# Performance work log

Measured on AMD Instinct MI355X. Metric: run time of the kernel, lower is better.

Reference implementation:

```python
import jax, jax.numpy as jnp
from jax import lax

D_MODEL = 1024
BATCH = 16
SEQ = 256
DEPTH = 2
DEC_BATCH = 8
DEC_SEQ = 2048
PAST_LEN = 256

GRID_W = 64
EPS = 1e-6
MLA_HEADS = 4
Q_LORA = 384
KV_LORA = 256
QK_NOPE = 128
QK_ROPE = 64
V_HEAD = 128
MLA_WIDTH = MLA_HEADS * V_HEAD
ROPE_BASE = 10000.0
Q_BLOCK = 128
LRU_WIDTH = 512
LRU_BLOCKS = 4
LRU_BLOCK = LRU_WIDTH // LRU_BLOCKS
CONV_W = 4
CONV_LEFT = 2
LRU_C = 8.0
IN_COLS = Q_LORA + KV_LORA + QK_ROPE + 2 * LRU_WIDTH
IN_SPLITS = (Q_LORA, Q_LORA + KV_LORA, Q_LORA + KV_LORA + QK_ROPE, Q_LORA + KV_LORA + QK_ROPE + LRU_WIDTH)
POOL_WINDOWS = (2, 4, 8, 16)
POOL_GROUP = D_MODEL // len(POOL_WINDOWS)
PEER_HEADS = 8
N_KEYS = 128
N_EXPERTS = N_KEYS * N_KEYS
PEER_DKEY = 256
PEER_TOPK = 16
PEER_CHUNK = 128


def rmsnorm(x, g):
    xf = x.astype(jnp.float32)
    y = xf * lax.rsqrt(jnp.mean(xf * xf, axis=-1, keepdims=True) + EPS)
    return (y * g.astype(jnp.float32)).astype(x.dtype)


def ada_params(cvec, w_mod, b_mod):
    m = jax.nn.silu(cvec) @ w_mod + b_mod
    return jnp.split(m[:, None, :], 6, axis=-1)


def axial_rope(n_tok):
    n_rows = n_tok // GRID_W
    rows = jnp.repeat(jnp.arange(n_rows, dtype=jnp.float32), GRID_W)
    cols = jnp.tile(jnp.arange(GRID_W, dtype=jnp.float32), n_rows)
    axis_dim = QK_ROPE // 2
    inv_freq = ROPE_BASE ** (-jnp.arange(0, axis_dim, 2, dtype=jnp.float32) / axis_dim)
    ang = jnp.concatenate([rows[:, None] * inv_freq, cols[:, None] * inv_freq], axis=-1)
    return jnp.cos(ang), jnp.sin(ang)


def apply_rope(x, cos, sin):
    xf = x.astype(jnp.float32)
    x1, x2 = xf[..., 0::2], xf[..., 1::2]
    rot = jnp.stack([x1 * cos - x2 * sin, x1 * sin + x2 * cos], axis=-1)
    return rot.reshape(x.shape).astype(x.dtype)


def mla_attention(q_nope, q_rope, k_nope, k_rope, v):
    B, Sq, H, _ = q_nope.shape
    nb = Sq // Q_BLOCK
    scale = (QK_NOPE + QK_ROPE) ** -0.5

    def to_blocks(t):
        return jnp.moveaxis(t.reshape(B, nb, Q_BLOCK, *t.shape[2:]), 1, 0)

    def one_block(qs):
        qn, qr = qs
        s = (jnp.einsum('bqhd,bkhd->bhqk', qn, k_nope).astype(jnp.float32)
             + jnp.einsum('bqhd,bkd->bhqk', qr, k_rope).astype(jnp.float32)) * scale
        p = jax.nn.softmax(s, axis=-1).astype(v.dtype)
        return jnp.einsum('bhqk,bkhd->bqhd', p, v)

    out = lax.map(one_block, (to_blocks(q_nope), to_blocks(q_rope)))
    return jnp.moveaxis(out, 0, 1).reshape(B, Sq, H * V_HEAD)


def depthwise_conv(x, w, b):
    S = x.shape[1]
    xp = jnp.pad(x, ((0, 0), (CONV_LEFT, CONV_W - 1 - CONV_LEFT), (0, 0)))
    y = xp[:, 0:S] * w[0]
    for k in range(1, CONV_W):
        y = y + xp[:, k:k + S] * w[k]
    return y + b


def rglru_coeffs(x, w_r, b_r, w_i, b_i, lam):
    B, S, _ = x.shape
    xf = x.astype(jnp.float32)
    xb = xf.reshape(B, S, LRU_BLOCKS, LRU_BLOCK)
    r = jax.nn.sigmoid(jnp.einsum('bsnc,ncd->bsnd', xb, w_r.astype(jnp.float32)).reshape(B, S, LRU_WIDTH) + b_r)
    i = jax.nn.sigmoid(jnp.einsum('bsnc,ncd->bsnd', xb, w_i.astype(jnp.float32)).reshape(B, S, LRU_WIDTH) + b_i)
    log_a = -LRU_C * r * jax.nn.softplus(-lam.astype(jnp.float32))
    a = jnp.exp(log_a)
    bx = jnp.sqrt(-jnp.expm1(2.0 * log_a)) * (i * xf)
    return a, bx


def linear_scan(a, bx, h0, reverse):
    def combine(l, r):
        a_l, b_l = l
        a_r, b_r = r
        return a_l * a_r, a_r * b_l + b_r
    A, Bc = lax.associative_scan(combine, (a, bx), axis=1, reverse=reverse)
    return A * h0[:, None, :] + Bc


def attn_lru_mixer(h, w_in, g_q, w_uq, g_kv, w_ukv, conv_w, conv_b, w_rg, b_rg, w_ig, b_ig, lam, w_o, ctx=None):
    B, S, _ = h.shape
    cq, ckv, krope, ux, ug = jnp.split(h @ w_in, IN_SPLITS, axis=-1)
    q = (rmsnorm(cq, g_q) @ w_uq).reshape(B, S, MLA_HEADS, QK_NOPE + QK_ROPE)
    q_nope, q_rope = q[..., :QK_NOPE], q[..., QK_NOPE:]
    ckv = rmsnorm(ckv, g_kv)
    if ctx is None:
        ckv_keys, krope_keys = ckv, krope
    else:
        ctx_ckv, ctx_krope, ctx_lru = ctx
        cos, sin = axial_rope(S)
        q_rope = apply_rope(q_rope, cos[:, None, :], sin[:, None, :])
        ckv_keys = jnp.concatenate([ctx_ckv.astype(ckv.dtype), ckv], axis=1)
        krope_keys = jnp.concatenate([ctx_krope.astype(krope.dtype), apply_rope(krope, cos, sin)], axis=1)
    Sk = ckv_keys.shape[1]
    kv = (ckv_keys @ w_ukv).reshape(B, Sk, MLA_HEADS, QK_NOPE + V_HEAD)
    attn = mla_attention(q_nope, q_rope, kv[..., :QK_NOPE], krope_keys, kv[..., QK_NOPE:])
    xc = depthwise_conv(ux, conv_w, conv_b)
    a_f, b_f = rglru_coeffs(xc, w_rg[0], b_rg[0], w_ig[0], b_ig[0], lam[0])
    a_b, b_b = rglru_coeffs(xc, w_rg[1], b_rg[1], w_ig[1], b_ig[1], lam[1])
    if ctx is None:
        h0_f = jnp.zeros((B, LRU_WIDTH), jnp.float32)
        h0_b = jnp.zeros((B, LRU_WIDTH), jnp.float32)
    else:
        h0_f = ctx_lru[:, 0].astype(jnp.float32)
        h0_b = ctx_lru[:, 1].astype(jnp.float32)
    h_f = linear_scan(a_f, b_f, h0_f, reverse=False)
    h_b = linear_scan(a_b, b_b, h0_b, reverse=True)
    rec = ((h_f + h_b) * jax.nn.gelu(ug.astype(jnp.float32))).astype(attn.dtype)
    out = jnp.concatenate([attn, rec], axis=-1) @ w_o
    if ctx is None:
        return out, (ckv, krope, jnp.stack([h_f[:, -1], h_b[:, 0]], axis=1))
    return out, None


def pool_mixer(h, w_pool, s_pool):
    B, S, _ = h.shape
    hf = h.astype(jnp.float32)
    cs = jnp.pad(jnp.cumsum(hf, axis=1), ((0, 0), (1, 0), (0, 0)))
    t = jnp.arange(S)
    outs = []
    for g, w in enumerate(POOL_WINDOWS):
        lo = jnp.clip(t - w // 2, 0, S)
        hi = jnp.clip(t + w - w // 2, 0, S)
        csg = cs[..., g * POOL_GROUP:(g + 1) * POOL_GROUP]
        mean = (csg[:, hi] - csg[:, lo]) / (hi - lo).astype(jnp.float32)[None, :, None]
        outs.append(mean - hf[..., g * POOL_GROUP:(g + 1) * POOL_GROUP])
    d = jnp.stack(outs, axis=2)
    y = jnp.einsum('bsgc,gcd->bsgd', d, w_pool.astype(jnp.float32)).reshape(B, S, D_MODEL)
    return (y * s_pool).astype(h.dtype)


def peer_ffn(h, w_q, sub_keys, u, v):
    B, S, D = h.shape
    xs = h.reshape((B * S) // PEER_CHUNK, PEER_CHUNK, D)
    half = PEER_DKEY // 2

    def chunk(xc):
        q = (xc @ w_q).reshape(PEER_CHUNK, PEER_HEADS, 2, half)
        s = jnp.einsum('thpc,hpnc->thpn', q, sub_keys).astype(jnp.float32)
        sv, si = lax.top_k(s, PEER_TOPK)
        cand = sv[..., 0, :, None] + sv[..., 1, None, :]
        cidx = si[..., 0, :, None] * N_KEYS + si[..., 1, None, :]
        fv, fi = lax.top_k(cand.reshape(PEER_CHUNK, PEER_HEADS, PEER_TOPK * PEER_TOPK), PEER_TOPK)
        eidx = jnp.take_along_axis(cidx.reshape(PEER_CHUNK, PEER_HEADS, PEER_TOPK * PEER_TOPK), fi, axis=-1)
        gates = jax.nn.softmax(fv, axis=-1)
        ue = jnp.take(u, eidx, axis=0)
        ve = jnp.take(v, eidx, axis=0)
        act = jax.nn.gelu(jnp.einsum('thkd,td->thk', ue, xc).astype(jnp.float32))
        return jnp.einsum('thk,thkd->td', (gates * act).astype(xc.dtype), ve)

    return lax.map(chunk, xs).reshape(B, S, D)


def setup_inputs(seed: int = 0) -> dict:
    key = jax.random.key(seed)
    ks = iter(jax.random.split(key, 64))

    def nrm(shape, s):
        return jax.random.normal(next(ks), shape, jnp.float32) * s

    def gain(n):
        return 1.0 + nrm((n,), 0.05)

    def lam_init():
        a_c = jax.random.uniform(next(ks), (2, LRU_WIDTH), jnp.float32, 0.9, 0.999)
        a = a_c ** (1.0 / LRU_C)
        return jnp.log(a) - jnp.log1p(-a)

    d_in = D_MODEL ** -0.5
    inp = {}
    inp['x_prompt'] = nrm((BATCH, SEQ, D_MODEL), 1.0)
    inp['x_sample'] = nrm((DEC_BATCH, DEC_SEQ, D_MODEL), 1.0)
    inp['cache_ckv_l0'] = nrm((DEC_BATCH, PAST_LEN, KV_LORA), 1.0)
    inp['cache_krope_l0'] = nrm((DEC_BATCH, PAST_LEN, QK_ROPE), 1.0)
    inp['state_lru_l0'] = nrm((DEC_BATCH, 2, LRU_WIDTH), 0.5)
    inp['c'] = nrm((DEC_BATCH, D_MODEL), 1.0)
    inp['c_ctx'] = nrm((D_MODEL,), 1.0)
    inp['w_mod_l0'] = nrm((D_MODEL, 6 * D_MODEL), 0.5 * d_in)
    inp['b_mod_l0'] = nrm((6 * D_MODEL,), 0.01)
    inp['w_mod_l1'] = nrm((D_MODEL, 6 * D_MODEL), 0.5 * d_in)
    inp['b_mod_l1'] = nrm((6 * D_MODEL,), 0.01)
    inp['g_mix_l0'] = gain(D_MODEL)
    inp['g_ffn_l0'] = gain(D_MODEL)
    inp['g_mix_l1'] = gain(D_MODEL)
    inp['g_ffn_l1'] = gain(D_MODEL)
    inp['w_in_l0'] = nrm((D_MODEL, IN_COLS), d_in)
    inp['g_q_l0'] = gain(Q_LORA)
    inp['w_uq_l0'] = nrm((Q_LORA, MLA_HEADS * (QK_NOPE + QK_ROPE)), Q_LORA ** -0.5)
    inp['g_kv_l0'] = gain(KV_LORA)
    inp['w_ukv_l0'] = nrm((KV_LORA, MLA_HEADS * (QK_NOPE + V_HEAD)), KV_LORA ** -0.5)
    inp['conv_w_l0'] = nrm((CONV_W, LRU_WIDTH), CONV_W ** -0.5)
    inp['conv_b_l0'] = nrm((LRU_WIDTH,), 0.01)
    inp['w_rg_l0'] = nrm((2, LRU_BLOCKS, LRU_BLOCK, LRU_BLOCK), LRU_BLOCK ** -0.5)
    inp['b_rg_l0'] = nrm((2, LRU_WIDTH), 0.01)
    inp['w_ig_l0'] = nrm((2, LRU_BLOCKS, LRU_BLOCK, LRU_BLOCK), LRU_BLOCK ** -0.5)
    inp['b_ig_l0'] = nrm((2, LRU_WIDTH), 0.01)
    inp['lam_l0'] = lam_init()
    inp['w_o_l0'] = nrm((MLA_WIDTH + LRU_WIDTH, D_MODEL), (MLA_WIDTH + LRU_WIDTH) ** -0.5)
    inp['w_pool_l1'] = nrm((len(POOL_WINDOWS), POOL_GROUP, POOL_GROUP), POOL_GROUP ** -0.5)
    inp['s_pool_l1'] = 1.0 + nrm((D_MODEL,), 0.1)
    for l in range(DEPTH):
        inp['peer_wq_l%d' % l] = nrm((D_MODEL, PEER_HEADS * PEER_DKEY), d_in)
        inp['peer_keys_l%d' % l] = nrm((PEER_HEADS, 2, N_KEYS, PEER_DKEY // 2), (PEER_DKEY // 2) ** -0.5)
        inp['peer_u_l%d' % l] = nrm((N_EXPERTS, D_MODEL), d_in)
        inp['peer_v_l%d' % l] = nrm((N_EXPERTS, D_MODEL), PEER_HEADS ** -0.5)
    inp['g_final'] = gain(D_MODEL)
    return inp


def reference(x_prompt, x_sample, cache_ckv_l0, cache_krope_l0, state_lru_l0, c, c_ctx,
              w_mod_l0, b_mod_l0, w_mod_l1, b_mod_l1,
              g_mix_l0, g_ffn_l0, g_mix_l1, g_ffn_l1,
              w_in_l0, g_q_l0, w_uq_l0, g_kv_l0, w_ukv_l0, conv_w_l0, conv_b_l0,
              w_rg_l0, b_rg_l0, w_ig_l0, b_ig_l0, lam_l0, w_o_l0,
              w_pool_l1, s_pool_l1,
              peer_wq_l0, peer_keys_l0, peer_u_l0, peer_v_l0,
# ... rest of the reference not shown
```

## Files before the change

### kernel.hip

```cpp
#include <hip/hip_runtime.h>
#include <hip/hip_cooperative_groups.h>
#include <cstdio>
#include <cstdint>
namespace cg = cooperative_groups;


typedef unsigned short bf16_t;
typedef unsigned char u8_t;
typedef float f32x16 __attribute__((ext_vector_type(16)));
typedef float f32x2 __attribute__((ext_vector_type(2)));
typedef unsigned u32x4 __attribute__((ext_vector_type(4)));
typedef float f32x4v __attribute__((ext_vector_type(4)));

#define T_TOK 20480
#define T_CTX 4096
#define R_KEYS 22528
#define NSTAGE 19
#define NTHR 512
#define NWV 8
#define LAS __attribute__((address_space(3)))

#define XB_TMO      128
#define XB_XCNT(j)  (256  + 64 * (j))
#define XB_XSUB(j)  (1280 + 64 * (j))
// ... 384 lines not shown
__device__ __forceinline__ void tr_item(const Params& p, int t) {
    if (t < NT_IN) { tr_tile(p.w_in, 1728, 1728, p.wt_in, 1024, (t % 16) * 64, (t / 16) * 64); return; } t -= NT_IN;
    if (t < NT_UQ) { tr_tile(p.w_uq, 768, 768, p.wt_uq, 384, (t % 6) * 64, (t / 6) * 64, 0.07216878364870322f * 1.4426950408889634f  ); return; } t -= NT_UQ;
    if (t < NT_UKV) {
        const int n0 = (t / 4) * 64, h = n0 >> 8, kv = (n0 >> 7) & 1, nn = kv * 512 + h * 128 + (n0 & 127);
        tr_tile(p.w_ukv, 1024, 1024, p.wt_ukv + ((ptrdiff_t)nn - n0) * 256, 256, (t % 4) * 64, n0); return; } t -= NT_UKV;
    if (t < NT_O) { tr_tile(p.w_o, 1024, 1024, p.wt_o, 1024, (t % 16) * 64, (t / 16) * 64); return; } t -= NT_O;
    if (t < NT_POOL) { const int g = t >> 4, tt = t & 15; tr_tile(p.w_pool + (size_t)g * 65536, 256, 256, p.wt_pool + (size_t)g * 65536, 256, (tt & 3) * 64, (tt >> 2) * 64); return; } t -= NT_POOL;
    if (t < NT_PQ) { tr_tile(p.peer_wq[0], 2048, 2048, p.wt_pq[0], 1024, (t % 16) * 64, (t / 16) * 64); return; } t -= NT_PQ;
    tr_tile(p.peer_wq[1], 2048, 2048, p.wt_pq[1], 1024, (t % 16) * 64, (t / 16) * 64);
}

__device__ void st_prologue(const Params& p) {
    const int tid = tidx(), lane = tid & 63, wid = tid >> 6;
    const int n_items = N_ADA + N_TR / 2 + N_CONV_ITEMS + N_FP8_ITEMS;
    for (int item = blockIdx.x; item < n_items; item += gridDim.x) {
        if (item < N_ADA) {
            float* svec = (float*)smem;
            float* red = (float*)(smem + 9 * 4096);
            __syncthreads();
            for (int i = tid; i < 9 * 1024; i += NTHR) { const int bc = i >> 10, k = i & 1023; const float cv = bc == 0 ? p.c_ctx[k] : p.c[(size_t)(bc - 1) * 1024 + k]; svec[i] = silu_(cv); }
            __syncthreads();
            const int cidx = item * 32 + (lane & 7) * 4, l = cidx / 6144, col = cidx % 6144, k0 = (wid * 8 + (lane >> 3)) * 16;
            const float* w = p.w_mod[l] + (size_t)k0 * 6144 + col;
            float acc[9][4];
#pragma unroll
            for (int b = 0; b < 9; ++b) { acc[b][0] = 0.f; acc[b][1] = 0.f; acc[b][2] = 0.f; acc[b][3] = 0.f; }
#pragma unroll 8
            for (int k = 0; k < 16; ++k) {
                const float4 wv = *(const float4*)(w + (size_t)k * 6144);
#pragma unroll
                for (int b = 0; b < 9; ++b) { const float sv = svec[b * 1024 + k0 + k]; acc[b][0] += wv.x * sv; acc[b][1] += wv.y * sv; acc[b][2] += wv.z * sv; acc[b][3] += wv.w * sv; }
            }
#pragma unroll
            for (int b = 0; b < 9; ++b)
#pragma unroll
                for (int j = 0; j < 4; ++j) { float v = acc[b][j]; v += __shfl_xor(v, 8); v += __shfl_xor(v, 16); v += __shfl_xor(v, 32); acc[b][j] = v; }
            if (lane < 8) {
#pragma unroll
                for (int b = 0; b < 9; ++b)
#pragma unroll
                    for (int j = 0; j < 4; ++j) red[(wid * 9 + b) * 32 + lane * 4 + j] = acc[b][j];
            }
            __syncthreads();
            for (int i = tid; i < 9 * 32; i += NTHR) {
                const int b = i >> 5, c = i & 31;
                const int ci = item * 32 + c, ll = ci / 6144, cc = ci % 6144;
                float v = 0.f;
#pragma unroll
                for (int w8 = 0; w8 < 8; ++w8) v += red[(w8 * 9 + b) * 32 + c];
                p.mod[(size_t)(ll * 9 + b) * 6144 + cc] = v + p.b_mod[ll][cc];
            }
        } else if (item < N_ADA + N_TR / 2) {
            tr_item(p, (item - N_ADA) * 2 + (tid >> 8));
        } else if (item < N_ADA + N_TR / 2 + N_CONV_ITEMS) {
            const int base = (item - N_ADA - N_TR / 2) * 4096;
            for (int i = tid; i < 4096; i += NTHR) { const int e = base + i; if (e < NE_TOTAL) conv_elem(p, e); }
        } else {
            const int row0 = ((item - N_ADA - N_TR / 2 - N_CONV_ITEMS) * NWV + wid) * 4;
            const int tb = row0 >> 14, er0 = row0 & 16383, l = tb >> 1;
            const float* src = ((tb & 1) ? p.peer_v[l] : p.peer_u[l]) + (size_t)er0 * 1024 + lane * 16;
            u8_t* dst = ((tb & 1) ? p.v8[l] : p.u8[l]) + (size_t)er0 * 512 + lane * 8;
            float* sc = ((tb & 1) ? p.sv[l] : p.su[l]) + er0;
            f32x4v f[4][4];
#pragma unroll
            for (int r = 0; r < 4; ++r)
#pragma unroll
                for (int j = 0; j < 4; ++j) f[r][j] = __builtin_nontemporal_load((const f32x4v*)(src + (size_t)r * 1024 + 4 * j));
#pragma unroll
            for (int r = 0; r < 4; ++r) {
                float am = 0.f, sq = 0.f;
#pragma unroll
                for (int j = 0; j < 4; ++j) {
                    am = fmaxf(fmaxf(am, fmaxf(fabsf(f[r][j][0]), fabsf(f[r][j][1]))), fmaxf(fabsf(f[r][j][2]), fabsf(f[r][j][3])));
                    sq += (f[r][j][0] * f[r][j][0] + f[r][j][1] * f[r][j][1]) + (f[r][j][2] * f[r][j][2] + f[r][j][3] * f[r][j][3]);
                }
                unsigned w[2]; float scale;
                if (tb & 1) {
                    sq = wave_sum(sq);
                    const float rms = sqrtf(sq * (1.f / 1024.f));
                    scale = rms > 0.f ? 0.3352f * rms : 1.f; const float inv = 1.f / scale;
#pragma unroll
                    for (int j = 0; j < 2; ++j) {
                        unsigned pk = 0u;
#pragma unroll
                        for (int i = 0; i < 8; ++i) {
                            const float x = f[r][2 * j + (i >> 2)][i & 3] * inv;
                            const int q = (int)fminf(fmaxf(rintf(x), -8.f), 7.f) + 8;
                            pk |= (unsigned)q << (8 * (i & 3) + 4 * (i >> 2));
                        }
                        w[j] = pk;
                    }
                } else {
                    sq = wave_sum(sq);
                    const float rms = sqrtf(sq * (1.f / 1024.f));
                    scale = rms > 0.f ? 0.3352f * rms : 1.f; const float inv = 1.f / scale;
#pragma unroll
                    for (int j = 0; j < 2; ++j) {
                        unsigned pk = 0u;
#pragma unroll
                        for (int i = 0; i < 8; ++i) {
                            const float x = f[r][2 * j + (i >> 2)][i & 3] * inv;
                            const int q = (int)fminf(fmaxf(rintf(x), -8.f), 7.f);
                            pk |= ((unsigned)q & 15u) << (4 * i);
                        }
                        w[j] = pk;
                    }
                }
                *(uint2*)(dst + (size_t)r * 512) = make_uint2(w[0], w[1]);
                if (lane == 0) sc[r] = scale;
            }
        }
    }
}

template <int FIRST>
__device__ void st_resnorm(const Params& p, int l) {
    const int lane = tidx() & 63, wid = tidx() >> 6, stride = gridDim.x * NWV;
    for (int T0 = blockIdx.x * NWV + wid; T0 < T_TOK; T0 += 2 * stride) {
        float4 xa[2][4]; uint4 xb[2][2]; uint4 ma[2][2];
#pragma unroll
        for (int u = 0; u < 2; ++u) {
            const int T = min(T0 + u * stride, T_TOK - 1);
            const uint4* mp = (const uint4*)(p.mix + (size_t)T * 1024 + lane * 16);
            if (FIRST) { const float* x0 = x_in_row(p, T) + lane * 16;
#pragma unroll
                for (int j = 0; j < 4; ++j) xa[u][j] = *(const float4*)(x0 + 4 * j); }
            else { const uint4* xp = (const uint4*)(p.xres + (size_t)T * 1024 + lane * 16); xb[u][0] = xp[0]; xb[u][1] = xp[1]; }
            ma[u][0] = mp[0]; ma[u][1] = mp[1];
        }
#pragma unroll
        for (int u = 0; u < 2; ++u) {
            const int T = T0 + u * stride;
            if (T < T_TOK) {
                const TokInfo ti = tokinfo(T);
                bf16_t* xr = p.xres + (size_t)T * 1024 + lane * 16;
                const float* gt = modv(p, l, ti.mi, 2) + lane * 16;
                float x0v[16];
                if (FIRST) {
#pragma unroll
                    for (int j = 0; j < 4; ++j) { x0v[4 * j] = xa[u][j].x; x0v[4 * j + 1] = xa[u][j].y; x0v[4 * j + 2] = xa[u][j].z; x0v[4 * j + 3] = xa[u][j].w; }
                } else { float t8[8]; unpack8(xb[u][0], t8);
#pragma unroll
                    for (int j = 0; j < 8; ++j) x0v[j] = t8[j];
                    unpack8(xb[u][1], t8);
#pragma unroll
                    for (int j = 0; j < 8; ++j) x0v[8 + j] = t8[j]; }
                float m[16]; { float t8[8]; unpack8(ma[u][0], t8);
#pragma unroll
                    for (int j = 0; j < 8; ++j) m[j] = t8[j];
                    unpack8(ma[u][1], t8);
#pragma unroll
                    for (int j = 0; j < 8; ++j) m[8 + j] = t8[j]; }
                float v[16]; float ss = 0.f;
#pragma unroll
                for (int j = 0; j < 4; ++j) {
                    float4 g = *(const float4*)(gt + 4 * j);
                    if (!FIRST) { const float4 sp = *(const float4*)(p.s_pool + lane * 16 + 4 * j); g.x *= sp.x; g.y *= sp.y; g.z *= sp.z; g.w *= sp.w; }
                    v[4 * j] = x0v[4 * j] + g.x * m[4 * j]; v[4 * j + 1] = x0v[4 * j + 1] + g.y * m[4 * j + 1]; v[4 * j + 2] = x0v[4 * j + 2] + g.z * m[4 * j + 2]; v[4 * j + 3] = x0v[4 * j + 3] + g.w * m[4 * j + 3];
                }
                { uint4* xw = (uint4*)xr;
                  xw[0] = make_uint4(pack_bf16(v[0], v[1]), pack_bf16(v[2], v[3]), pack_bf16(v[4], v[5]), pack_bf16(v[6], v[7]));
                  xw[1] = make_uint4(pack_bf16(v[8], v[9]), pack_bf16(v[10], v[11]), pack_bf16(v[12], v[13]), pack_bf16(v[14], v[15])); }
#pragma unroll
                for (int j = 0; j < 16; ++j) ss += v[j] * v[j];
                ss = wave_sum(ss);
                const float rstd = rsqrtf(ss * (1.f / 1024.f) + 1e-6f);
                const float* sh = modv(p, l, ti.mi, 3) + lane * 16; const float* sc = modv(p, l, ti.mi, 4) + lane * 16; const float* gg = p.g_ffn[l] + lane * 16;
                float hval[16]; float hm = 0.f;
#pragma unroll
                for (int j = 0; j < 16; ++j) { hval[j] = v[j] * rstd * gg[j] * (1.f + sc[j]) + sh[j]; hm = fmaxf(hm, fabsf(hval[j])); }
                unsigned w[8];
#pragma unroll
                for (int j = 0; j < 8; ++j) w[j] = pack_bf16(hval[2 * j], hval[2 * j + 1]);
                uint4* d = (uint4*)(p.hbuf + (size_t)T * 1024 + lane * 16);
                d[0] = make_uint4(w[0], w[1], w[2], w[3]); d[1] = make_uint4(w[4], w[5], w[6], w[7]);
                hm = wave_max(hm);
                const float hs = hm > 0.f ? hm * (1.f / 119.f) : 1.f, hinv = 1.f / hs;
                unsigned ph[2] = {0u, 0u}, pl[2] = {0u, 0u};
#pragma unroll
                for (int j = 0; j < 16; ++j) {
                    const int h8 = (int)rintf(hval[j] * hinv);
                    const int lo = ((h8 + 8) & 15) - 8, hi = (h8 - lo) >> 4;
                    ph[j >> 3] |= ((unsigned)hi & 15u) << (4 * (j & 7)); pl[j >> 3] |= ((unsigned)lo & 15u) << (4 * (j & 7));
                }
                *(uint2*)(p.hqh + (size_t)T * 128 + lane * 2) = make_uint2(ph[0], ph[1]);
                *(uint2*)(p.hql + (size_t)T * 128 + lane * 2) = make_uint2(pl[0], pl[1]);
                if (lane == 0) p.hsc[T] = hs;
            }
        }
    }
}

template <int SRC>
__device__ void st_norm(const Params& p, int l, int which, const float* g, bf16_t* dst) {
    const int lane = tidx() & 63, wid = tidx() >> 6, stride = gridDim.x * NWV;
    for (int T0 = blockIdx.x * NWV + wid; T0 < T_TOK; T0 += 2 * stride) {
        float v[2][16];
#pragma unroll
        for (int u = 0; u < 2; ++u) {
            const int T = min(T0 + u * stride, T_TOK - 1);
            const float* src = x_in_row(p, T) + lane * 16;
#pragma unroll
            for (int j = 0; j < 4; ++j) { const float4 f = *(const float4*)(src + 4 * j); v[u][4 * j] = f.x; v[u][4 * j + 1] = f.y; v[u][4 * j + 2] = f.z; v[u][4 * j + 3] = f.w; }
        }
#pragma unroll
        for (int u = 0; u < 2; ++u) {
            const int T = T0 + u * stride;
            if (T < T_TOK) {
                const TokInfo ti = tokinfo(T);
                float ss = 0.f;
#pragma unroll
                for (int j = 0; j < 16; ++j) ss += v[u][j] * v[u][j];
                ss = wave_sum(ss);
                const float rstd = rsqrtf(ss * (1.f / 1024.f) + 1e-6f);
                const float* sh = modv(p, l, ti.mi, which ? 3 : 0) + lane * 16; const float* sc = modv(p, l, ti.mi, which ? 4 : 1) + lane * 16; const float* gg = g + lane * 16;
                unsigned w[8];
#pragma unroll
                for (int j = 0; j < 8; ++j) w[j] = pack_bf16(v[u][2 * j] * rstd * gg[2 * j] * (1.f + sc[2 * j]) + sh[2 * j], v[u][2 * j + 1] * rstd * gg[2 * j + 1] * (1.f + sc[2 * j + 1]) + sh[2 * j + 1]);
                uint4* d = (uint4*)(dst + (size_t)T * 1024 + lane * 16);
                d[0] = make_uint4(w[0], w[1], w[2], w[3]); d[1] = make_uint4(w[4], w[5], w[6], w[7]);
            }
        }
    }
}

struct EpiStoreBf16 {
    static constexpr bool PERM = true;
    bf16_t* O; int ldc;
    __device__ __forceinline__ void operator()(const pg8::f32x4 (&acc)[2][2][4][2], const pg8::Unit& u, int wr, int wc, int fr, int fq) const {
#pragma unroll
        for (int ai = 0; ai < 2; ++ai)
#pragma unroll
            for (int m = 0; m < 4; ++m) {
                bf16_t* rowp = O + (size_t)(u.pm * 256 + ai * 128 + wr * 64 + m * 16 + fr) * ldc + u.pn * 256 + wc * 32 + 8 * fq;
#pragma unroll
                for (int bj = 0; bj < 2; ++bj) {
                    const pg8::f32x4 v0 = acc[ai][bj][m][0], v1 = acc[ai][bj][m][1];
                    *(uint4*)(rowp + bj * 128) = make_uint4(pack_bf16(v0[0], v0[1]), pack_bf16(v0[2], v0[3]), pack_bf16(v1[0], v1[1]), pack_bf16(v1[2], v1[3]));
                }
            }
    }
};
__device__ void st_gemm1(const Params& p) {
    pg8::TileOrder S; S.nN = 7; S.total = 80 * 7; S.A = (const char*)p.hbuf; S.B = (const char*)p.wt_in; S.tA = (size_t)256 * 1024 * 2; S.tB = (size_t)256 * 1024 * 2;
    EpiStoreBf16 E; E.O = p.P; E.ldc = 1792;
    pg8::gemm_phase<EpiStoreBf16, pg8::TileOrder, true, true>((LAS unsigned char*)smem, 1024, 1024, 1024, S, E);
}

__device__ void st_postproj(const Params& p) {
    const int lane = tidx() & 63, wid = tidx() >> 6;
    float* o_ckv = p.out + 20971520, *o_kr = p.out + 22020096;
    for (int T = blockIdx.x * NWV + wid; T < T_TOK; T += gridDim.x * NWV) {
        const TokInfo ti = tokinfo(T);
        const bf16_t* Pr = p.P + (size_t)T * 1792;
        float cq[8], ck[8];
#pragma unroll
        for (int j = 0; j < 8; ++j) { cq[j] = 0.f; ck[j] = 0.f; }
        if (lane < 48) unpack8(*(const uint4*)(Pr + lane * 8), cq);
        if (lane < 32) unpack8(*(const uint4*)(Pr + 384 + lane * 8), ck);
        float s1 = 0.f, s2 = 0.f;
#pragma unroll
        for (int j = 0; j < 8; ++j) { s1 += cq[j] * cq[j]; s2 += ck[j] * ck[j]; }
        s1 = wave_sum(s1); s2 = wave_sum(s2);
        const float r1 = rsqrtf(s1 * (1.f / 384.f) + 1e-6f), r2 = rsqrtf(s2 * (1.f / 256.f) + 1e-6f);
        if (lane < 48) {
            const float4 ga = *(const float4*)(p.g_q + lane * 8), gb = *(const float4*)(p.g_q + lane * 8 + 4);
            uint4 o; o.x = pack_bf16(cq[0] * r1 * ga.x, cq[1] * r1 * ga.y); o.y = pack_bf16(cq[2] * r1 * ga.z, cq[3] * r1 * ga.w);
            o.z = pack_bf16(cq[4] * r1 * gb.x, cq[5] * r1 * gb.y); o.w = pack_bf16(cq[6] * r1 * gb.z, cq[7] * r1 * gb.w);
            *(uint4*)(p.cqn + (size_t)T * 384 + lane * 8) = o;
        }
        if (lane < 32) {
            const float4 ga = *(const float4*)(p.g_kv + lane * 8), gb = *(const float4*)(p.g_kv + lane * 8 + 4);
            float y[8] = {ck[0] * r2 * ga.x, ck[1] * r2 * ga.y, ck[2] * r2 * ga.z, ck[3] * r2 * ga.w, ck[4] * r2 * gb.x, ck[5] * r2 * gb.y, ck[6] * r2 * gb.z, ck[7] * r2 * gb.w};
            uint4 o; o.x = pack_bf16(y[0], y[1]); o.y = pack_bf16(y[2], y[3]); o.z = pack_bf16(y[4], y[5]); o.w = pack_bf16(y[6], y[7]);
            *(uint4*)(p.ckvk + (size_t)ti.keyrow * 256 + lane * 8) = o;
            if (!ti.smp) { float4* d = (float4*)(o_ckv + (size_t)T * 256 + lane * 8); d[0] = make_float4(y[0], y[1], y[2], y[3]); d[1] = make_float4(y[4], y[5], y[6], y[7]); }
        }
        if (lane < 8) {
            float v[8]; unpack8(*(const uint4*)(Pr + 640 + lane * 8), v);
            float y[8];
            if (ti.smp) {
                const int gr = ti.s >> 6, gc = ti.s & 63;
#pragma unroll
                for (int i = 0; i < 4; ++i) {
                    const int pr = lane * 4 + i;
                    const float cs = pr < 16 ? p.ropetab[gr * 16 + pr] : p.ropetab[1024 + gc * 16 + (pr - 16)];
                    const float sn = pr < 16 ? p.ropetab[512 + gr * 16 + pr] : p.ropetab[2048 + gc * 16 + (pr - 16)];
                    y[2 * i] = v[2 * i] * cs - v[2 * i + 1] * sn; y[2 * i + 1] = v[2 * i] * sn + v[2 * i + 1] * cs;
                }
            } else {
#pragma unroll
                for (int i = 0; i < 8; ++i) y[i] = v[i];
                float4* d = (float4*)(o_kr + (size_t)T * 64 + lane * 8); d[0] = make_float4(v[0], v[1], v[2], v[3]); d[1] = make_float4(v[4], v[5], v[6], v[7]);
            }
            uint4 o; o.x = pack_bf16(y[0], y[1]); o.y = pack_bf16(y[2], y[3]); o.z = pack_bf16(y[4], y[5]); o.w = pack_bf16(y[6], y[7]);
            *(uint4*)(p.kropek + (size_t)ti.keyrow * 64 + lane * 8) = o;
        }
        {
            const int ch = lane * 8;
            float y[8];
            { const float4 a = *(const float4*)(p.conv_b + ch), b = *(const float4*)(p.conv_b + ch + 4); y[0] = a.x; y[1] = a.y; y[2] = a.z; y[3] = a.w; y[4] = b.x; y[5] = b.y; y[6] = b.z; y[7] = b.w; }
#pragma unroll
            for (int k = 0; k < 4; ++k) {
                const int s2i = ti.s + k - 2;
                if (s2i >= 0 && s2i < ti.S) {
// ... 398 lines not shown
#define FP4B(dw, b) __builtin_amdgcn_cvt_scalef32_pk_bf16_fp4(dw, 1.0f, b)
__device__ void st_peer_gather(const Params& p, int l) {
    const int lane = tidx() & 63, wid = __builtin_amdgcn_readfirstlane(tidx() >> 6), g = lane >> 3, pc = lane & 7;
    const u8_t* U = p.u8[l]; const u8_t* V = p.v8[l]; const float* SU = p.su[l]; const float* SV = p.sv[l];
    const bool b0 = (lane & 1) != 0, b1 = (lane & 2) != 0, b2 = (lane & 4) != 0, b3 = (lane & 8) != 0;
    const int stride = gridDim.x * NWV, Tfirst = blockIdx.x * NWV + wid;
    const int ka = 16 * g + pc, kb = ka + 8;
    LAS unsigned* eo_l = (LAS unsigned*)(smem + wid * GT_WAVE_LDS);
    LAS float* zw_l = (LAS float*)(smem + wid * GT_WAVE_LDS + GT_TPW * 512);
    LAS unsigned char* wq_l = (LAS unsigned char*)(smem + wid * GT_WAVE_LDS + GT_TPW * 1024);
    LAS float* tsc_l = (LAS float*)(smem + wid * GT_WAVE_LDS + GT_TPW * 1152);
    const int vj = lane & 15, vg = lane >> 4;
    unsigned selb[4];
#pragma unroll
    for (int bb = 0; bb < 4; ++bb) selb[bb] = (0x0C0C0C0Cu & ~(0xFFu << (8 * (lane & 3)))) | ((unsigned)bb << (8 * (lane & 3)));
#pragma unroll 1
    for (int Tr = Tfirst; Tr < T_TOK; Tr += stride * GT_TPW) {
#pragma unroll
        for (int k = 0; k < GT_TPW; ++k) {
            const int T = Tr + k * stride;
            if (T < T_TOK) { const int2 e = *(const int2*)(p.eidx + (size_t)T * 128 + 2 * lane); *(LAS u32x2*)(eo_l + k * 128 + 2 * lane) = (u32x2){(unsigned)e.x * 512u, (unsigned)e.y * 512u}; }
        }
        __builtin_amdgcn_wave_barrier();
#pragma unroll 1
        for (int c = 0; c < 4; ++c) {
#pragma unroll 1
            for (int k = 0; k < GT_TPW; ++k) {
                const int T = Tr + k * stride;
                if (T >= T_TOK) break;
                u32x4 eo[4];
#pragma unroll
                for (int q = 0; q < 4; ++q) eo[q] = *(LAS const u32x4*)(eo_l + k * 128 + 16 * g + 4 * q);
                const u32x4 hh4 = *(const u32x4*)(p.hqh + (size_t)T * 128 + c * 32 + pc * 4), hl4 = *(const u32x4*)(p.hql + (size_t)T * 128 + c * 32 + pc * 4);
                u32x4 r[16];
#pragma unroll
                for (int i = 0; i < 16; ++i) r[i] = *(const u32x4*)(U + (eo[i >> 2][i & 3] + (unsigned)(c * 128 + pc * 16)));
                float za = 0.f, zb = 0.f;
                if (c > 0) { za = zw_l[k * 128 + ka]; zb = zw_l[k * 128 + kb]; }
#pragma unroll
                for (int hh = 0; hh < 2; ++hh) {
                    float d[8];
#pragma unroll
                    for (int ii = 0; ii < 8; ++ii) {
                        int ah = 0, al = 0;
#pragma unroll
                        for (int q = 0; q < 4; ++q) { ah = __builtin_amdgcn_sdot8((int)r[8 * hh + ii][q], (int)hh4[q], ah, false); al = __builtin_amdgcn_sdot8((int)r[8 * hh + ii][q], (int)hl4[q], al, false); }
                        d[ii] = (float)(ah * 16 + al);
                    }
                    float a4[4], a2[2];
#pragma unroll
                    for (int j = 0; j < 4; ++j) { const float kp = b2 ? d[j + 4] : d[j], sn = b2 ? d[j] : d[j + 4]; a4[j] = kp + DPP_F(sn, 0x141); }
#pragma unroll
                    for (int j = 0; j < 2; ++j) { const float kp = b1 ? a4[j + 2] : a4[j], sn = b1 ? a4[j] : a4[j + 2]; a2[j] = kp + DPP_F(sn, 0x4E); }
                    const float kp = b0 ? a2[1] : a2[0], sn = b0 ? a2[0] : a2[1];
                    const float z = kp + DPP_F(sn, 0xB1);
                    if (hh == 0) za += z; else zb += z;
                }
                if (c < 3) { zw_l[k * 128 + ka] = za; zw_l[k * 128 + kb] = zb; }
                else {
                    const unsigned ea = eo_l[k * 128 + ka] >> 9, eb = eo_l[k * 128 + kb] >> 9;
                    const float ga = p.gates[(size_t)T * 128 + ka], gb = p.gates[(size_t)T * 128 + kb];
                    const float hs = p.hsc[T];
                    const float wa = ga * gelu_tanh(za * (SU[ea] * hs)) * SV[ea], wb = gb * gelu_tanh(zb * (SU[eb] * hs)) * SV[eb];
                    const float wmax = wave_max(fmaxf(fabsf(wa), fabsf(wb)));
                    const float winv = wmax > 0.f ? 127.f / wmax : 0.f;
                    const float qa = rintf(wa * winv), qb = rintf(wb * winv);
                    wq_l[k * 128 + ka] = (unsigned char)(int)qa; wq_l[k * 128 + kb] = (unsigned char)(int)qb;
                    const float qs = wave_sum(qa + qb);
                    if (lane == 0) { tsc_l[k * 2] = wmax * (1.f / 127.f); tsc_l[k * 2 + 1] = 8.f * qs; }
                }
            }
        }
        __builtin_amdgcn_wave_barrier();
#pragma unroll 1
        for (int c = 0; c < 4; ++c) {
#pragma unroll 1
            for (int k = 0; k < GT_TPW; ++k) {
                const int T = Tr + k * stride;
                if (T >= T_TOK) break;
                i32x4 acc[4];
#pragma unroll
                for (int a = 0; a < 4; ++a) acc[a] = (i32x4){0, 0, 0, 0};
#pragma unroll
                for (int hf = 0; hf < 2; ++hf) {
                    u32x4 eo[4];
#pragma unroll
                    for (int q = 0; q < 4; ++q) eo[q] = *(LAS const u32x4*)(eo_l + k * 128 + 32 * vg + 16 * hf + 4 * q);
                    const u32x4 W = *(LAS const u32x4*)(wq_l + k * 128 + 32 * vg + 16 * hf);
                    u32x2 r[16];
#pragma unroll
                    for (int i = 0; i < 16; ++i) r[i] = *(const u32x2*)(V + (eo[i >> 2][i & 3] + (unsigned)(c * 128 + vj * 8)));
#pragma unroll
                    for (int i = 0; i < 16; ++i) {
                        i32x4 B, A;
                        B[0] = (int)(r[i][0] & 0x0F0F0F0Fu); B[1] = (int)((r[i][0] >> 4) & 0x0F0F0F0Fu); B[2] = (int)(r[i][1] & 0x0F0F0F0Fu); B[3] = (int)((r[i][1] >> 4) & 0x0F0F0F0Fu);
                        const unsigned sw = __builtin_amdgcn_perm(0u, W[i >> 2], selb[i & 3]);
#pragma unroll
                        for (int d = 0; d < 4; ++d) A[d] = ((vj >> 2) == d) ? (int)sw : 0;
                        acc[i & 3] = __builtin_amdgcn_mfma_i32_16x16x64_i8(A, B, acc[i & 3], 0, 0, 0);
                    }
                }
                const i32x4 tot = (acc[0] + acc[1]) + (acc[2] + acc[3]);
                const float sc = tsc_l[k * 2], c8 = tsc_l[k * 2 + 1];
                *(uint2*)(p.mix + (size_t)T * 1024 + c * 256 + vj * 16 + vg * 4) = make_uint2(pack_bf16(((float)tot[0] - c8) * sc, ((float)tot[1] - c8) * sc), pack_bf16(((float)tot[2] - c8) * sc, ((float)tot[3] - c8) * sc));
            }
        }
        __builtin_amdgcn_wave_barrier();
    }
    asm volatile("s_waitcnt vmcnt(0)" ::: "memory");
#pragma unroll 1
    for (int T = Tfirst; T < T_TOK; T += stride) {
        const TokInfo ti = tokinfo(T);
        const int cb = lane * 16;
        float o16[16];
        { const uint4* op = (const uint4*)(p.mix + (size_t)T * 1024 + cb); float t8[8]; unpack8(op[0], t8);
#pragma unroll
          for (int j = 0; j < 8; ++j) o16[j] = t8[j];
          unpack8(op[1], t8);
#pragma unroll
          for (int j = 0; j < 8; ++j) o16[8 + j] = t8[j]; }
        bf16_t* xr = p.xres + (size_t)T * 1024 + cb;
        const float* gt = modv(p, l, ti.mi, 5) + cb;
        float xn[16]; float ss = 0.f;
        { const uint4* xp = (const uint4*)xr; float t8[8]; unpack8(xp[0], t8);
#pragma unroll
          for (int j = 0; j < 8; ++j) xn[j] = t8[j] + gt[j] * o16[j];
          unpack8(xp[1], t8);
#pragma unroll
          for (int j = 0; j < 8; ++j) xn[8 + j] = t8[j] + gt[8 + j] * o16[8 + j]; }
#pragma unroll
        for (int j = 0; j < 16; ++j) ss += xn[j] * xn[j];
        ss = wave_sum(ss);
        const float rstd = rsqrtf(ss * (1.f / 1024.f) + 1e-6f);
        if (l == 0) {
#pragma unroll
            for (int j = 0; j < 1; ++j) { uint4* xw = (uint4*)xr;
                xw[0] = make_uint4(pack_bf16(xn[0], xn[1]), pack_bf16(xn[2], xn[3]), pack_bf16(xn[4], xn[5]), pack_bf16(xn[6], xn[7]));
                xw[1] = make_uint4(pack_bf16(xn[8], xn[9]), pack_bf16(xn[10], xn[11]), pack_bf16(xn[12], xn[13]), pack_bf16(xn[14], xn[15])); }
            const float* sh = modv(p, 1, ti.mi, 0) + cb; const float* sc = modv(p, 1, ti.mi, 1) + cb; const float* gg = p.g_mix[1] + cb;
            unsigned w[8];
#pragma unroll
            for (int j = 0; j < 8; ++j) w[j] = pack_bf16(xn[2 * j] * rstd * gg[2 * j] * (1.f + sc[2 * j]) + sh[2 * j], xn[2 * j + 1] * rstd * gg[2 * j + 1] * (1.f + sc[2 * j + 1]) + sh[2 * j + 1]);
            uint4* dd = (uint4*)(p.h3 + (size_t)T * 1024 + cb);
            dd[0] = make_uint4(w[0], w[1], w[2], w[3]); dd[1] = make_uint4(w[4], w[5], w[6], w[7]);
        } else {
            const float* gg = p.g_final + cb;
            float* y = p.out + (size_t)T * 1024 + cb;
#pragma unroll
            for (int j = 0; j < 4; ++j) *(float4*)(y + 4 * j) = make_float4(xn[4 * j] * rstd * gg[4 * j], xn[4 * j + 1] * rstd * gg[4 * j + 1], xn[4 * j + 2] * rstd * gg[4 * j + 2], xn[4 * j + 3] * rstd * gg[4 * j + 3]);
        }
    }
}

template <int W>
__device__ __forceinline__ void pool_tok(const Params& p, int T, int ck) {
    const TokInfo ti = tokinfo(T);
    const bf16_t* base = p.h3 + (size_t)(T - ti.s) * 1024 + ck * 8;
    uint4 raw[W];
#pragma unroll
    for (int k = 0; k < W; ++k) {
        const int t2 = ti.s - W / 2 + k;
        raw[k] = (t2 >= 0 && t2 < ti.S) ? *(const uint4*)(base + (size_t)t2 * 1024) : make_uint4(0u, 0u, 0u, 0u);
    }
    float acc[8];
#pragma unroll
    for (int j = 0; j < 8; ++j) acc[j] = 0.f;
#pragma unroll
    for (int k = 0; k < W; ++k) { float f[8]; unpack8(raw[k], f);
#pragma unroll
        for (int j = 0; j < 8; ++j) acc[j] += f[j]; }
    float c[8]; unpack8(raw[W / 2], c);
    const int lo = max(ti.s - W / 2, 0), hi = min(ti.s + W / 2, ti.S);
    const float inv = 1.f / (float)(hi - lo);
    uint4 o;
    o.x = pack_bf16(acc[0] * inv - c[0], acc[1] * inv - c[1]); o.y = pack_bf16(acc[2] * inv - c[2], acc[3] * inv - c[3]);
    o.z = pack_bf16(acc[4] * inv - c[4], acc[5] * inv - c[5]); o.w = pack_bf16(acc[6] * inv - c[6], acc[7] * inv - c[7]);
    *(uint4*)(p.hbuf + (size_t)T * 1024 + ck * 8) = o;
}
__device__ void st_pool(const Params& p) {
    const int tid = tidx(), lane = tid & 63, wv = tid >> 6, g = wv & 3, ck = g * 32 + (lane & 31), tsub = (wv >> 2) * 2 + (lane >> 5);
    const int per = (T_TOK + gridDim.x - 1) / gridDim.x, Tb = blockIdx.x * per, Te = min(Tb + per, T_TOK);
    for (int T = Tb + tsub; T < Te; T += 4) {
        if (g == 0) pool_tok<2>(p, T, ck); else if (g == 1) pool_tok<4>(p, T, ck); else if (g == 2) pool_tok<8>(p, T, ck); else pool_tok<16>(p, T, ck);
    }
}

__device__ void st_gemm_pool(const Params& p) {
    struct OrderPool {
        const char* A; const char* B;
        __device__ __forceinline__ bool next(int i, pg8::Unit& u) const {
            const int item = blockIdx.x + i * gridDim.x; if (item >= 80 * 4) return false;
            const int lt = item >> 3; u.pn = lt & 3; u.pm = (lt >> 2) * 8 + (item & 7);
            u.A = A + (size_t)u.pm * 256 * 1024 * 2 + (size_t)u.pn * 256 * 2; u.B = B + (size_t)u.pn * 256 * 256 * 2; return true;
        }
    } S; S.A = (const char*)p.hbuf; S.B = (const char*)p.wt_pool;
    EpiStoreBf16 E; E.O = p.mix; E.ldc = 1024;
    pg8::gemm_phase<EpiStoreBf16, OrderPool, true, true>((LAS unsigned char*)smem, 1024, 256, 256, S, E);
}

__device__ __forceinline__ void run_stage(const Params& p, int s) {
#ifdef ONLY_STAGE
    if (s != ONLY_STAGE) return;
#endif
    switch (s) {
        case 0: st_prologue(p); break;
        case 1: st_norm<0>(p, 0, 0, p.g_mix[0], p.hbuf); break;
        case 2: st_gemm1(p); break;
        case 3: st_postproj(p); break;
        case 4: st_gemm234(p); break;
        case 18: st_gates(p); break;
        case 5: st_attn_s1(p); break;
        case 6: st_scan3(p); break;
        case 7: st_gemm_o(p); break;
        case 8: st_resnorm<1>(p, 0); break;
        case 9: st_gemm_pq(p, 0); break;
        case 11: st_peer_gather(p, 0); break;
        case 12: st_pool(p); break;
        case 13: st_gemm_pool(p); break;
        case 14: st_resnorm<0>(p, 1); break;
        case 15: st_gemm_pq(p, 1); break;
        case 17: st_peer_gather(p, 1); break;
        default: break;
    }
}

__global__ void __launch_bounds__(NTHR, 2) fwd_mega(Params p) {
    cg::grid_group grid = cg::this_grid();
    volatile LAS unsigned* st = (volatile LAS unsigned*)(smem + 131072);
    if (threadIdx.x == 0) { st[0] = 0; st[1] = 0; st[2] = 0; st[3] = 0; }
    wtab_init();
    __syncthreads();
    XcdBarrier b = xcd_barrier_post(p.bar, st);
    if (p.bar == nullptr) grid.sync();
#ifndef REP_MASK
#define REP_MASK 0
#endif
#define MK_ST(k) run_stage(p, k); if ((REP_MASK >> (k)) & 1) { xcd_barrier(b); run_stage(p, k); } if ((k) != 17) xcd_barrier(b);
    MK_ST(0) MK_ST(1) MK_ST(2) MK_ST(3) run_stage(p, 4); MK_ST(18) MK_ST(5) MK_ST(6) MK_ST(7) MK_ST(8) MK_ST(9) MK_ST(11) MK_ST(12) MK_ST(13) MK_ST(14) MK_ST(15) MK_ST(17)
}

extern "C" void kernel_launch(void* const* d_in, const int* in_sizes, int n_in, void* d_out, int out_size, void* d_ws, size_t ws_size, hipStream_t stream) {
    constexpr size_t kDynLds = 131072 + 512;
    static int grid_blocks = 0;
    if (!grid_blocks) {
        int dev = 0, cus = 0, per_cu = 0;
        (void)hipGetDevice(&dev);
        (void)hipDeviceGetAttribute(&cus, hipDeviceAttributeMultiprocessorCount, dev);
        (void)hipFuncSetAttribute((const void*)fwd_mega, hipFuncAttributeMaxDynamicSharedMemorySize, (int)kDynLds);
        (void)hipOccupancyMaxActiveBlocksPerMultiprocessor(&per_cu, fwd_mega, NTHR, kDynLds);
        if (per_cu > 1) per_cu = 1;
        if (per_cu < 1) per_cu = 1;
        grid_blocks = cus * per_cu;
    }
    Params p{};
    const float* const* in = (const float* const*)d_in;
    p.x_prompt = in[0]; p.x_sample = in[1]; p.cache_ckv = in[2]; p.cache_krope = in[3]; p.state_lru = in[4]; p.c = in[5]; p.c_ctx = in[6];
    p.w_mod[0] = in[7]; p.b_mod[0] = in[8]; p.w_mod[1] = in[9]; p.b_mod[1] = in[10];
    p.g_mix[0] = in[11]; p.g_ffn[0] = in[12]; p.g_mix[1] = in[13]; p.g_ffn[1] = in[14];
    p.w_in = in[15]; p.g_q = in[16]; p.w_uq = in[17]; p.g_kv = in[18]; p.w_ukv = in[19]; p.conv_w = in[20]; p.conv_b = in[21];
    p.w_rg = in[22]; p.b_rg = in[23]; p.w_ig = in[24]; p.b_ig = in[25]; p.lam = in[26]; p.w_o = in[27]; p.w_pool = in[28]; p.s_pool = in[29];
    p.peer_wq[0] = in[30]; p.peer_keys[0] = in[31]; p.peer_u[0] = in[32]; p.peer_v[0] = in[33];
    p.peer_wq[1] = in[34]; p.peer_keys[1] = in[35]; p.peer_u[1] = in[36]; p.peer_v[1] = in[37];
    p.g_final = in[38];
    p.out = (float*)d_out;
    char* base = (char*)d_ws; size_t off = 0;
    auto take = [&](size_t bytes) { char* r = base + off; off += (bytes + 255) & ~(size_t)255; return r; };
    const size_t MiB = 1u << 20;
    p.bar = (unsigned*)take(16384);
    p.mod = (float*)take((size_t)2 * 9 * 6144 * 4);
    p.ropetab = (float*)take(3072 * 4); p.spl = (float*)take(1024 * 4);
    p.wt_in = (bf16_t*)take((size_t)NW_IN * 2); p.wt_uq = (bf16_t*)take((size_t)NW_UQ * 2); p.wt_ukv = (bf16_t*)take((size_t)NW_UKV * 2);
    p.wt_gate = (bf16_t*)take((size_t)NW_GATE * 2); p.wt_o = (bf16_t*)take((size_t)NW_O * 2); p.wt_pool = (bf16_t*)take((size_t)NW_POOL * 2);
    p.wt_pq[0] = (bf16_t*)take((size_t)NW_PQ * 2); p.wt_pq[1] = (bf16_t*)take((size_t)NW_PQ * 2);
    p.keysb[0] = (bf16_t*)take((size_t)NW_KEYS * 2); p.keysb[1] = (bf16_t*)take((size_t)NW_KEYS * 2);
    for (int l = 0; l < 2; ++l) { p.u8[l] = (u8_t*)take(16 * MiB); p.v8[l] = (u8_t*)take(16 * MiB); p.su[l] = (float*)take(65536); p.sv[l] = (float*)take(65536); }
    char* regX = take(80 * MiB);
    char* regQ = take(80 * MiB);
    char* regH = take(40 * MiB);
    p.P = (bf16_t*)regX; p.a = (float*)regX; p.a1m = (bf16_t*)regX; p.xres = (bf16_t*)regX;
    p.bxb = (bf16_t*)regQ; p.q = (bf16_t*)(regQ + 40 * MiB); p.agg = (float*)(regQ + 70 * MiB); p.qp = (bf16_t*)regQ; p.h3 = (bf16_t*)regQ;
    p.hbuf = (bf16_t*)regH;
    p.cqn = (bf16_t*)take((size_t)T_TOK * 384 * 2); p.ckvk = (bf16_t*)take((size_t)R_KEYS * 256 * 2); p.kropek = (bf16_t*)take((size_t)R_KEYS * 64 * 2);
    p.xc = (bf16_t*)take((size_t)T_TOK * 512 * 2); p.ug = (bf16_t*)take((size_t)T_TOK * 512 * 2);
    p.mix = p.xc;
    p.Kn = (bf16_t*)take((size_t)R_KEYS * 512 * 2); p.vT = (bf16_t*)take((size_t)R_KEYS * 512 * 2);
    p.zbuf = (float*)p.vT; p.wbuf = p.zbuf + (size_t)T_TOK * 128;
    p.hqh = (unsigned*)p.cqn; p.hql = (unsigned*)p.ckvk; p.hsc = (float*)p.kropek;
    p.gates = (float*)p.Kn; p.eidx = (int*)((char*)p.Kn + (size_t)T_TOK * 128 * 4);
    if (off > ws_size) fprintf(stderr, "workspace too small: need %zu have %zu\n", off, ws_size);
    (void)hipMemsetAsync(d_ws, 0, 16384, stream);
    void* args[] = {&p};
    hipError_t e = hipLaunchCooperativeKernel((void*)fwd_mega, dim3(grid_blocks), dim3(NTHR), args, kDynLds, stream);
    if (e != hipSuccess) fprintf(stderr, "cooperative launch failed: %s (grid %d)\n", hipGetErrorString(e), grid_blocks);
}
```

Before: 1.594 ms.

## Commute pooling past the per-group projection and fold it into the residual epilogue

Drops the separate pooling stage and its grid barrier. The per-group pool projection now runs directly on the normalized activations h3. The centred pooling (window mean minus centre) is applied afterwards to the projected output inside the residual/norm epilogue, which relies on pooling being linear and the projection being block-diagonal per channel group. This removes one full pass over the activations and one barrier, but adds strided neighbour reads of the mix buffer in the epilogue and changes bf16 rounding order.

Result: no change. 1.584 ms (-0.7%).

```diff
diff --git a/kernel.hip b/kernel.hip
--- a/kernel.hip
+++ b/kernel.hip
@@ -560,6 +560,34 @@
                     unpack8(ma[u][1], t8);
 #pragma unroll
                     for (int j = 0; j < 8; ++j) m[8 + j] = t8[j]; }
+                if (!FIRST) {
+                    const int W = 2 << (lane >> 4), wlo = max(ti.s - (W >> 1), 0), whi = min(ti.s + (W >> 1), ti.S);
+                    const bf16_t* base = p.mix + (size_t)(T - ti.s) * 1024 + lane * 16;
+                    float pa[16];
+#pragma unroll
+                    for (int j = 0; j < 16; ++j) pa[j] = 0.f;
+#pragma unroll 1
+                    for (int kc = 0; kc < 16; kc += 4) {
+                        uint4 ra[4][2];
+#pragma unroll
+                        for (int k = 0; k < 4; ++k) {
+                            const int t2 = ti.s - (W >> 1) + kc + k;
+                            const bool ok = (kc + k < W) && t2 >= wlo && t2 < whi;
+                            const uint4* rp = (const uint4*)(base + (size_t)(ok ? t2 : ti.s) * 1024);
+                            ra[k][0] = ok ? rp[0] : make_uint4(0u, 0u, 0u, 0u); ra[k][1] = ok ? rp[1] : make_uint4(0u, 0u, 0u, 0u);
+                        }
+#pragma unroll
+                        for (int k = 0; k < 4; ++k) { float t8[8]; unpack8(ra[k][0], t8);
+#pragma unroll
+                            for (int j = 0; j < 8; ++j) pa[j] += t8[j];
+                            unpack8(ra[k][1], t8);
+#pragma unroll
+                            for (int j = 0; j < 8; ++j) pa[8 + j] += t8[j]; }
+                    }
+                    const float winv = 1.f / (float)(whi - wlo);
+#pragma unroll
+                    for (int j = 0; j < 16; ++j) m[j] = pa[j] * winv - m[j];
+                }
                 float v[16]; float ss = 0.f;
 #pragma unroll
                 for (int j = 0; j < 4; ++j) {
@@ -1264,39 +1292,6 @@
     }
 }
 
-template <int W>
-__device__ __forceinline__ void pool_tok(const Params& p, int T, int ck) {
-    const TokInfo ti = tokinfo(T);
-    const bf16_t* base = p.h3 + (size_t)(T - ti.s) * 1024 + ck * 8;
-    uint4 raw[W];
-#pragma unroll
-    for (int k = 0; k < W; ++k) {
-        const int t2 = ti.s - W / 2 + k;
-        raw[k] = (t2 >= 0 && t2 < ti.S) ? *(const uint4*)(base + (size_t)t2 * 1024) : make_uint4(0u, 0u, 0u, 0u);
-    }
-    float acc[8];
-#pragma unroll
-    for (int j = 0; j < 8; ++j) acc[j] = 0.f;
-#pragma unroll
-    for (int k = 0; k < W; ++k) { float f[8]; unpack8(raw[k], f);
-#pragma unroll
-        for (int j = 0; j < 8; ++j) acc[j] += f[j]; }
-    float c[8]; unpack8(raw[W / 2], c);
-    const int lo = max(ti.s - W / 2, 0), hi = min(ti.s + W / 2, ti.S);
-    const float inv = 1.f / (float)(hi - lo);
-    uint4 o;
-    o.x = pack_bf16(acc[0] * inv - c[0], acc[1] * inv - c[1]); o.y = pack_bf16(acc[2] * inv - c[2], acc[3] * inv - c[3]);
-    o.z = pack_bf16(acc[4] * inv - c[4], acc[5] * inv - c[5]); o.w = pack_bf16(acc[6] * inv - c[6], acc[7] * inv - c[7]);
-    *(uint4*)(p.hbuf + (size_t)T * 1024 + ck * 8) = o;
-}
-__device__ void st_pool(const Params& p) {
-    const int tid = tidx(), lane = tid & 63, wv = tid >> 6, g = wv & 3, ck = g * 32 + (lane & 31), tsub = (wv >> 2) * 2 + (lane >> 5);
-    const int per = (T_TOK + gridDim.x - 1) / gridDim.x, Tb = blockIdx.x * per, Te = min(Tb + per, T_TOK);
-    for (int T = Tb + tsub; T < Te; T += 4) {
-        if (g == 0) pool_tok<2>(p, T, ck); else if (g == 1) pool_tok<4>(p, T, ck); else if (g == 2) pool_tok<8>(p, T, ck); else pool_tok<16>(p, T, ck);
-    }
-}
-
 __device__ void st_gemm_pool(const Params& p) {
     struct OrderPool {
         const char* A; const char* B;
@@ -1305,7 +1300,7 @@
             const int lt = item >> 3; u.pn = lt & 3; u.pm = (lt >> 2) * 8 + (item & 7);
             u.A = A + (size_t)u.pm * 256 * 1024 * 2 + (size_t)u.pn * 256 * 2; u.B = B + (size_t)u.pn * 256 * 256 * 2; return true;
         }
-    } S; S.A = (const char*)p.hbuf; S.B = (const char*)p.wt_pool;
+    } S; S.A = (const char*)p.h3; S.B = (const char*)p.wt_pool;
     EpiStoreBf16 E; E.O = p.mix; E.ldc = 1024;
     pg8::gemm_phase<EpiStoreBf16, OrderPool, true, true>((LAS unsigned char*)smem, 1024, 256, 256, S, E);
 }
@@ -1327,7 +1322,6 @@
         case 8: st_resnorm<1>(p, 0); break;
         case 9: st_gemm_pq(p, 0); break;
         case 11: st_peer_gather(p, 0); break;
-        case 12: st_pool(p); break;
         case 13: st_gemm_pool(p); break;
         case 14: st_resnorm<0>(p, 1); break;
         case 15: st_gemm_pq(p, 1); break;
@@ -1348,7 +1342,7 @@
 #define REP_MASK 0
 #endif
 #define MK_ST(k) run_stage(p, k); if ((REP_MASK >> (k)) & 1) { xcd_barrier(b); run_stage(p, k); } if ((k) != 17) xcd_barrier(b);
-    MK_ST(0) MK_ST(1) MK_ST(2) MK_ST(3) run_stage(p, 4); MK_ST(18) MK_ST(5) MK_ST(6) MK_ST(7) MK_ST(8) MK_ST(9) MK_ST(11) MK_ST(12) MK_ST(13) MK_ST(14) MK_ST(15) MK_ST(17)
+    MK_ST(0) MK_ST(1) MK_ST(2) MK_ST(3) run_stage(p, 4); MK_ST(18) MK_ST(5) MK_ST(6) MK_ST(7) MK_ST(8) MK_ST(9) MK_ST(11) MK_ST(13) MK_ST(14) MK_ST(15) MK_ST(17)
 }
 
 extern "C" void kernel_launch(void* const* d_in, const int* in_sizes, int n_in, void* d_out, int out_size, void* d_ws, size_t ws_size, hipStream_t stream) {
```
